# Performance work log

Measured on AMD Instinct MI355X. Metric: run time of the kernel, lower is better.

## Reference

```python
"""Hybrid bidirectional encoder trunk (1 layer) applied to two request groups with shared weights.

Inputs:  x_prompt (BATCH, SEQ, D_MODEL), x_sample (DEC_BATCH, DEC_SEQ, D_MODEL), plus weights.
Outputs: (y_prompt (BATCH, SEQ, D_MODEL), y_sample (DEC_BATCH, DEC_SEQ, D_MODEL)).

Per layer: RMSNorm -> one combined input projection whose columns feed
  branch A: bidirectional S5 diagonal complex state-space layer (associative scan) + GLU to D_MODEL,
  branch B: bidirectional HGRN2 gated linear recurrence with state expansion (chunkwise) + per-head RMSNorm,
            swish output gate, projection to D_MODEL,
  per-channel sigmoid gates (from the same projection) merge the two branches, one output projection,
  residual add; RMSNorm -> PEER product-key single-neuron expert retrieval -> residual add.
Final RMSNorm. 16 learned meta tokens are prepended and dropped from the outputs.
"""
import math
import jax, jax.numpy as jnp
from jax import lax
import numpy as np

D_MODEL = 1024
BATCH = 1
SEQ = 16384
DEPTH = 1
DEC_BATCH = 2
DEC_SEQ = 16384

N_META = 16
EPS = 1e-6
S5_WIDTH = D_MODEL // 2
S5_GROUP = 16
S5_GROUPS = S5_WIDTH // S5_GROUP
S5_STATE = 64
S5_DT_MIN = 0.001
S5_DT_MAX = 0.1
HG_WIDTH = D_MODEL // 2
HG_HEAD_DIM = 128
HG_HEADS = HG_WIDTH // HG_HEAD_DIM
HG_CHUNK = 64
HG_PAD = HG_CHUNK - N_META
PEER_HEADS = 8
PEER_KEYS = 128
PEER_EXPERTS = PEER_KEYS * PEER_KEYS
PEER_QDIM = 256
PEER_HALF = PEER_QDIM // 2
PEER_TOPK = 16
PEER_BLOCK = 256
IN_SIZES = (S5_WIDTH, HG_WIDTH, HG_WIDTH, HG_WIDTH, HG_WIDTH, HG_WIDTH, D_MODEL, D_MODEL)
IN_COLS = S5_WIDTH + 5 * HG_WIDTH + 2 * D_MODEL


def rmsnorm(x, g):
    xf = x.astype(jnp.float32)
    y = xf * lax.rsqrt(jnp.mean(xf * xf, axis=-1, keepdims=True) + EPS) * g.astype(jnp.float32)
    return y.astype(x.dtype)


def _s5_combine(e1, e2):
    a1, b1 = e1
    a2, b2 = e2
    return a1 * a2, a2 * b1 + b2


def s5_mixer(u, lam_re, lam_im, log_step, b_re, b_im, c_re, c_im, d_skip):
    bsz, t, _ = u.shape
    f32 = jnp.float32
    uf = u.astype(f32).reshape(bsz, t, S5_GROUPS, S5_GROUP)
    bu = lax.complex(jnp.einsum('gnc,btgc->btgn', b_re.astype(f32), uf),
                     jnp.einsum('gnc,btgc->btgn', b_im.astype(f32), uf))
    state = None
    for direction in (0, 1):
        lam = lax.complex(lam_re[direction].astype(f32), lam_im[direction].astype(f32))
        step = jnp.exp(log_step[direction].astype(f32))[:, None]
        lam_bar = jnp.exp(lam * step)
        x_in = bu * ((lam_bar - 1.0) / lam)
        a = jnp.broadcast_to(lam_bar, x_in.shape)
        _, xs = lax.associative_scan(_s5_combine, (a, x_in), axis=1, reverse=(direction == 1))
        state = xs if state is None else state + xs
    c_mat = lax.complex(c_re.astype(f32), c_im.astype(f32))
    y = jnp.real(jnp.einsum('gcn,btgn->btgc', c_mat, state)).reshape(bsz, t, S5_WIDTH)
    y = y + d_skip.astype(f32) * u.astype(f32)
    return y.astype(u.dtype)


def hgrn2_chunked(q, log_f, k, v):
    bsz, t, h, dk = q.shape
    dv = v.shape[-1]
    n = t // HG_CHUNK

    def to_chunks(z):
        return z.reshape(bsz, n, HG_CHUNK, h, z.shape[-1]).transpose(1, 0, 3, 2, 4)

    qc, gc, kc, vc = to_chunks(q), to_chunks(log_f), to_chunks(k), to_chunks(v)
    b = jnp.cumsum(gc, axis=3)
    b_last = b[:, :, :, -1:, :]
    q_dec = qc * jnp.exp(b)
    k_inv = kc * jnp.exp(-b)
    k_end = kc * jnp.exp(b_last - b)
    mask = jnp.tril(jnp.ones((HG_CHUNK, HG_CHUNK), dtype=bool))
    scores = jnp.where(mask, jnp.einsum('nbhtd,nbhsd->nbhts', q_dec, k_inv), 0.0)
    o_intra = jnp.einsum('nbhts,nbhsv->nbhtv', scores, vc)
    chunk_kv = jnp.einsum('nbhsd,nbhsv->nbhdv', k_end, vc)
    decay = jnp.exp(b_last[:, :, :, 0, :])

    def step(s_prev, xs):
        q_d, dec, kv = xs
        o = jnp.einsum('bhtd,bhdv->bhtv', q_d, s_prev)
        return dec[..., None] * s_prev + kv, o

    s0 = jnp.zeros((bsz, h, dk, dv), jnp.float32)
    _, o_inter = lax.scan(step, s0, (q_dec, decay, chunk_kv))
    o = o_intra + o_inter
    return o.transpose(1, 0, 3, 2, 4).reshape(bsz, t, h, dv)


def hgrn2_mixer(q_pre, f_fwd, f_bwd, i_in, lb, norm_g):
    bsz, t, _ = q_pre.shape

    def heads(z):
        return z.astype(jnp.float32).reshape(bsz, t, HG_HEADS, HG_HEAD_DIM)

    def pad(z):
        return jnp.pad(z, ((0, 0), (HG_PAD, 0), (0, 0), (0, 0)))

    def flip(z):
        return jnp.flip(z, axis=1)

    q = pad(jax.nn.silu(heads(q_pre)))
    v = pad(heads(i_in))
    lbh = lb.astype(jnp.float32).reshape(HG_HEADS, HG_HEAD_DIM)
    o = None
    for direction, f_pre in enumerate((f_fwd, f_bwd)):
        g = lbh + (1.0 - lbh) * jax.nn.sigmoid(heads(f_pre))
        log_f = pad(jnp.log(g))
        k = pad(1.0 - g)
        if direction == 0:
            od = hgrn2_chunked(q, log_f, k, v)
        else:
            od = flip(hgrn2_chunked(flip(q), flip(log_f), flip(k), flip(v)))
        o = od if o is None else o + od
    o = o[:, HG_PAD:]
    o = o * lax.rsqrt(jnp.mean(o * o, axis=-1, keepdims=True) + EPS)
    return o.reshape(bsz, t, HG_WIDTH) * norm_g.astype(jnp.float32)


def peer(h, w_q, keys, u_tab, v_tab):
    bsz, t, d = h.shape
    flat = h.reshape(-1, d)
    n = flat.shape[0]
    nblk = -(-n // PEER_BLOCK)
    flat = jnp.pad(flat, ((0, nblk * PEER_BLOCK - n), (0, 0))).reshape(nblk, PEER_BLOCK, d)

    def block(hb):
        q = (hb @ w_q).reshape(PEER_BLOCK, PEER_HEADS, 2, PEER_HALF)
        s = jnp.einsum('nhpd,hpkd->nhpk', q, keys).astype(jnp.float32)
        s_top, i_top = lax.top_k(s, PEER_TOPK)
        cand = s_top[:, :, 0, :, None] + s_top[:, :, 1, None, :]
        c_top, c_idx = lax.top_k(cand.reshape(PEER_BLOCK, PEER_HEADS, PEER_TOPK * PEER_TOPK), PEER_TOPK)
        i1 = jnp.take_along_axis(i_top[:, :, 0], c_idx // PEER_TOPK, axis=-1)
        i2 = jnp.take_along_axis(i_top[:, :, 1], c_idx % PEER_TOPK, axis=-1)
        expert = i1 * PEER_KEYS + i2
        gate = jax.nn.softmax(c_top, axis=-1)
        act = jax.nn.gelu(jnp.einsum('nd,nhkd->nhk', hb, u_tab[expert]).astype(jnp.float32), approximate=False)
        return jnp.einsum('nhk,nhkd->nd', (gate * act).astype(hb.dtype), v_tab[expert])

    out = lax.map(block, flat).reshape(-1, d)[:n]
    return out.reshape(bsz, t, d)


def encoder(x, meta, norm1_g, w_in, s5_lam_re, s5_lam_im, s5_log_step, s5_b_re, s5_b_im,
            s5_c_re, s5_c_im, s5_d, w_glu, hg_lb, hg_norm_g, w_hg_out, w_out, norm2_g,
            peer_wq, peer_keys, peer_u, peer_v, final_g):
    bsz = x.shape[0]
    meta_b = jnp.broadcast_to(meta.astype(x.dtype)[None], (bsz, N_META, D_MODEL))
    hs = jnp.concatenate([meta_b, x], axis=1)
    lbs = jnp.cumsum(jax.nn.softmax(hg_lb.astype(jnp.float32), axis=0), axis=0)
    split_at = [int(c) for c in np.cumsum(IN_SIZES)[:-1]]
    for l in range(DEPTH):
        h = rmsnorm(hs, norm1_g[l])
        z = h @ w_in[l]
        u_s5, q_pre, f_fwd, f_bwd, i_in, o_gate, gate_a, gate_b = jnp.split(z, split_at, axis=-1)
        y_s5 = s5_mixer(u_s5, s5_lam_re[l], s5_lam_im[l], s5_log_step[l], s5_b_re[l], s5_b_im[l],
                        s5_c_re[l], s5_c_im[l], s5_d[l])
        ga, gb = jnp.split(jax.nn.gelu(y_s5, approximate=False) @ w_glu[l], 2, axis=-1)
        y_a = ga * jax.nn.sigmoid(gb)
        y_hg = hgrn2_mixer(q_pre, f_fwd, f_bwd, i_in, lbs[l], hg_norm_g[l]) * jax.nn.silu(o_gate.astype(jnp.float32))
        y_b = y_hg.astype(hs.dtype) @ w_hg_out[l]
        mixed = jax.nn.sigmoid(gate_a) * y_a + jax.nn.sigmoid(gate_b) * y_b
        hs = hs + mixed @ w_out[l]
        hs = hs + peer(rmsnorm(hs, norm2_g[l]), peer_wq[l], peer_keys[l], peer_u[l], peer_v[l])
    return rmsnorm(hs, final_g)[:, N_META:]


def setup_inputs(seed: int = 0) -> dict:
    key = jax.random.key(seed)
    ks = jax.random.split(key, 26)
    f32 = jnp.float32

    def nrm(k, shape, s):
        return jax.random.normal(k, shape, f32) * s

    lam_shape = (DEPTH, 2, S5_GROUPS, S5_STATE)
    n_idx = jnp.arange(S5_STATE, dtype=f32)
    log_lo, log_hi = math.log(S5_DT_MIN), math.log(S5_DT_MAX)
    return {
        "x_prompt": nrm(ks[0], (BATCH, SEQ, D_MODEL), 1.0),
        "x_sample": nrm(ks[1], (DEC_BATCH, DEC_SEQ, D_MODEL), 1.0),
        "meta": nrm(ks[2], (N_META, D_MODEL), 1.0),
        "norm1_g": 1.0 + nrm(ks[3], (DEPTH, D_MODEL), 0.01),
        "w_in": nrm(ks[4], (DEPTH, D_MODEL, IN_COLS), D_MODEL ** -0.5),
        "s5_lam_re": -0.5 + nrm(ks[5], lam_shape, 0.01),
        "s5_lam_im": math.pi * n_idx + nrm(ks[6], lam_shape, 0.01),
        "s5_log_step": log_lo + jax.random.uniform(ks[7], (DEPTH, 2, S5_GROUPS), f32) * (log_hi - log_lo),
        "s5_b_re": nrm(ks[8], (DEPTH, S5_GROUPS, S5_STATE, S5_GROUP), (2 * S5_GROUP) ** -0.5),
        "s5_b_im": nrm(ks[9], (DEPTH, S5_GROUPS, S5_STATE, S5_GROUP), (2 * S5_GROUP) ** -0.5),
        "s5_c_re": nrm(ks[10], (DEPTH, S5_GROUPS, S5_GROUP, S5_STATE), S5_STATE ** -0.5),
        "s5_c_im": nrm(ks[11], (DEPTH, S5_GROUPS, S5_GROUP, S5_STATE), S5_STATE ** -0.5),
        "s5_d": nrm(ks[12], (DEPTH, S5_WIDTH), 1.0),
        "w_glu": nrm(ks[13], (DEPTH, S5_WIDTH, 2 * D_MODEL), S5_WIDTH ** -0.5),
        "hg_lb": nrm(ks[14], (DEPTH + 1, HG_WIDTH), 0.1),
        "hg_norm_g": 1.0 + nrm(ks[15], (DEPTH, HG_WIDTH), 0.01),
        "w_hg_out": nrm(ks[16], (DEPTH, HG_WIDTH, D_MODEL), HG_WIDTH ** -0.5),
        "w_out": nrm(ks[17], (DEPTH, D_MODEL, D_MODEL), D_MODEL ** -0.5),
        "norm2_g": 1.0 + nrm(ks[18], (DEPTH, D_MODEL), 0.01),
        "peer_wq": nrm(ks[19], (DEPTH, D_MODEL, PEER_HEADS * PEER_QDIM), D_MODEL ** -0.5),
        "peer_keys": nrm(ks[20], (DEPTH, PEER_HEADS, 2, PEER_KEYS, PEER_HALF), PEER_HALF ** -0.5),
        "peer_u": nrm(ks[21], (DEPTH, PEER_EXPERTS, D_MODEL), D_MODEL ** -0.5),
        "peer_v": nrm(ks[22], (DEPTH, PEER_EXPERTS, D_MODEL), 0.2),
        "final_g": 1.0 + nrm(ks[23], (D_MODEL,), 0.01),
    }


def reference(x_prompt, x_sample, meta, norm1_g, w_in, s5_lam_re, s5_lam_im, s5_log_step, s5_b_re,
              s5_b_im, s5_c_re, s5_c_im, s5_d, w_glu, hg_lb, hg_norm_g, w_hg_out, w_out, norm2_g,
              peer_wq, peer_keys, peer_u, peer_v, final_g):
    y_prompt = encoder(x_prompt, meta, norm1_g, w_in, s5_lam_re, s5_lam_im, s5_log_step, s5_b_re,
                       s5_b_im, s5_c_re, s5_c_im, s5_d, w_glu, hg_lb, hg_norm_g, w_hg_out, w_out,
                       norm2_g, peer_wq, peer_keys, peer_u, peer_v, final_g)
    y_sample = encoder(x_sample, meta, norm1_g, w_in, s5_lam_re, s5_lam_im, s5_log_step, s5_b_re,
                       s5_b_im, s5_c_re, s5_c_im, s5_d, w_glu, hg_lb, hg_norm_g, w_hg_out, w_out,
                       norm2_g, peer_wq, peer_keys, peer_u, peer_v, final_g)
    return (y_prompt, y_sample)
```

## Files before the change

kernel.hip:

```cpp
#include <hip/hip_runtime.h>
#include <hip/hip_cooperative_groups.h>
#include <cstdio>
#include <cstdint>
#include <cmath>
namespace cg = cooperative_groups;

typedef unsigned short u16;
typedef __attribute__((ext_vector_type(8))) short bf16x8;
typedef __attribute__((ext_vector_type(16))) float f32x16;

#define MFMA32(a, b, c) __builtin_amdgcn_mfma_f32_32x32x16_bf16((a), (b), (c), 0, 0, 0)
#define ROWMAP(r, lane) (((r) & 3) + 8 * ((r) >> 2) + 4 * ((lane) >> 5))

constexpr int TP = 16448;
constexpr int NP = 3 * TP;
constexpr int NCH = 257;
constexpr int NCHT = 771;
constexpr int NR = 49152;
constexpr int ZLD = 2560;
constexpr int NTHR = 512;
constexpr int VSM = 64512;
constexpr int SMEM_BYTES = 256 * 264 * 2;

constexpr size_t OFF_WIN = 0;
constexpr size_t OFF_WGLU = OFF_WIN + 5120ull * 1024 * 2;
constexpr size_t OFF_WHG = OFF_WGLU + 2048ull * 512 * 2;
constexpr size_t OFF_WOUT = OFF_WHG + 1024ull * 512 * 2;
constexpr size_t OFF_WQ = OFF_WOUT + 1024ull * 1024 * 2;
constexpr size_t OFF_KEYS = OFF_WQ + 2048ull * 1024 * 2;
constexpr size_t OFF_H = OFF_KEYS + 16ull * 128 * 128 * 2;
constexpr size_t OFF_ZA = OFF_H + (size_t)NP * 1024 * 2;
constexpr size_t OFF_KV = OFF_ZA + (size_t)NP * 2560 * 2;
constexpr size_t OFF_DEC = OFF_KV + 8ull * 257 * 16384 * 2;
constexpr size_t OFF_YHG = OFF_DEC + 8ull * 257 * 128 * 4;
constexpr size_t OFF_CNT = OFF_YHG + (size_t)NP * 512 * 2;
constexpr size_t WS_TOTAL = OFF_CNT + 256;
constexpr size_t O2_PW = 0;
constexpr size_t O2_COEF = O2_PW + 32ull * 2 * 65 * 64 * 8;
constexpr size_t O2_KTAB = O2_COEF + 32ull * 2 * 64 * 8;
constexpr size_t O2_MCAT = O2_KTAB + 32ull * 2 * 64 * 256 * 4;
constexpr size_t O2_QM = O2_MCAT + 32ull * 1024 * 1280 * 2;
constexpr size_t O2_E = O2_QM + 32ull * 256 * 1024 * 2;
constexpr size_t O2_CARRY = O2_E + 32ull * 771 * 256 * 4;
constexpr size_t O2_YS5 = O2_CARRY + 32ull * 771 * 256 * 2;
constexpr size_t O2_TOTAL = O2_YS5 + (size_t)NP * 512 * 2;
static_assert(WS_TOTAL <= 536870912ull, "ws too big");
static_assert(O2_TOTAL <= 201326592ull, "out scratch too big");

struct Params {
  const float* in[24];
  float* out;
  char* ws;
};


__device__ __forceinline__ int tid_() { int v = threadIdx.x; asm volatile("" : "+v"(v)); return v; }
__device__ __forceinline__ int bid_() { int v = blockIdx.x; asm volatile("" : "+s"(v)); return v; }
#define IDX_DECL const int tidx_ = tid_(); const int bidx_ = bid_(); (void)tidx_; (void)bidx_;
typedef __attribute__((ext_vector_type(2))) __bf16 bf16v2_t;
typedef __attribute__((ext_vector_type(2))) float f32v2_t;
__device__ __forceinline__ u16 f2bf(float f) { return __builtin_bit_cast(u16, (__bf16)f); }
__device__ __forceinline__ float bf2f(u16 h) { return __uint_as_float(((unsigned)h) << 16); }
__device__ __forceinline__ unsigned pack2(float a, float b) { f32v2_t v = {a, b}; return __builtin_bit_cast(unsigned, __builtin_convertvector(v, bf16v2_t)); }
__device__ __forceinline__ float lo2f(unsigned u) { return __uint_as_float(u << 16); }
__device__ __forceinline__ float hi2f(unsigned u) { return __uint_as_float(u & 0xFFFF0000u); }
__device__ __forceinline__ float sigm(float x) { return __builtin_amdgcn_rcpf(1.f + __expf(-x)); }
__device__ __forceinline__ float silu(float x) { return x * __builtin_amdgcn_rcpf(1.f + __expf(-x)); }
__device__ __forceinline__ float gelu(float x) { return 0.5f * x * (1.f + erff(x * 0.70710678118654752f)); }
__device__ __forceinline__ const float* xrow(const Params& p, int r) {
  return (r < 16384) ? (p.in[0] + (size_t)r * 1024) : (p.in[1] + (size_t)(r - 16384) * 1024);
}
__device__ __forceinline__ float wsum(float v) {
  v += __shfl_xor(v, 1); v += __shfl_xor(v, 2); v += __shfl_xor(v, 4);
  v += __shfl_xor(v, 8); v += __shfl_xor(v, 16); v += __shfl_xor(v, 32);
  return v;
}
__device__ __forceinline__ void ins16(float (&a)[16], float v) {
#pragma unroll
  for (int j = 0; j < 16; j++) { float hi = fmaxf(a[j], v); v = fminf(a[j], v); a[j] = hi; }
}
__device__ __forceinline__ uint4 zero4() { return make_uint4(0u, 0u, 0u, 0u); }


__device__ __forceinline__ bool xcd_tile(int it, int MT, int NT, int& mt, int& nt) {
  IDX_DECL
  constexpr int MH = 4;
  const int x = bidx_ & 7, lb = bidx_ >> 3, nb = gridDim.x >> 3;
  const int L = lb + it * nb;
  const int per = NT * MH;
  const int jr = L / per, q = L - jr * per;
  const int r = x + 8 * jr;
  mt = r * MH + (q % MH); nt = q / MH;
  return r * MH < MT;
}

template <class LA, class LB>
__device__ __forceinline__ void gemm_main(f32x16 (&acc)[2][2], const int K, LA la, LB lb, char* smem, const int tid) {
  u16* sA = (u16*)smem;
  u16* sB = sA + 128 * 72;
  const int lane = tid & 63, w = tid >> 6, wm = w >> 1, wn = w & 1;
#pragma unroll
  for (int i = 0; i < 2; i++)
#pragma unroll
    for (int j = 0; j < 2; j++)
#pragma unroll
      for (int r = 0; r < 16; r++) acc[i][j][r] = 0.f;
  uint4 ra[4], rb[4];
#pragma unroll
  for (int i = 0; i < 4; i++) {
    const int id = tid + 256 * i;
    ra[i] = la(id >> 3, (id & 7) * 8);
    rb[i] = lb(id >> 3, (id & 7) * 8);
  }
  for (int k0 = 0; k0 < K; k0 += 64) {
    __syncthreads();
#pragma unroll
    for (int i = 0; i < 4; i++) {
      const int id = tid + 256 * i;
      const int r = id >> 3, kc = (id & 7) * 8;
      *(uint4*)&sA[r * 72 + kc] = ra[i];
      *(uint4*)&sB[r * 72 + kc] = rb[i];
    }
    __syncthreads();
    if (k0 + 64 < K) {
#pragma unroll
      for (int i = 0; i < 4; i++) {
        const int id = tid + 256 * i;
        ra[i] = la(id >> 3, k0 + 64 + (id & 7) * 8);
        rb[i] = lb(id >> 3, k0 + 64 + (id & 7) * 8);
      }
    }
#pragma unroll
    for (int kk = 0; kk < 4; kk++) {
      const int ko = kk * 16 + 8 * (lane >> 5);
      const bf16x8 a0 = *(const bf16x8*)&sA[(64 * wm + (lane & 31)) * 72 + ko];
      const bf16x8 a1 = *(const bf16x8*)&sA[(64 * wm + 32 + (lane & 31)) * 72 + ko];
      const bf16x8 b0 = *(const bf16x8*)&sB[(64 * wn + (lane & 31)) * 72 + ko];
      const bf16x8 b1 = *(const bf16x8*)&sB[(64 * wn + 32 + (lane & 31)) * 72 + ko];
      acc[0][0] = MFMA32(a0, b0, acc[0][0]);
      acc[0][1] = MFMA32(a0, b1, acc[0][1]);
      acc[1][0] = MFMA32(a1, b0, acc[1][0]);
      acc[1][1] = MFMA32(a1, b1, acc[1][1]);
    }
  }
}


typedef __attribute__((ext_vector_type(4))) float f32x4;
__device__ __forceinline__ int lds_byte(int r, int c) {
  const int st = (r >> 4) * 2 + (c >> 5), ob = (r & 15) * 64 + (c & 31) * 2;
  return st * 1024 + (ob ^ (((ob >> 9) & 1) << 5));
}
__device__ __forceinline__ void stage_rc(int b, int& R, int& C) {
  const int st = b >> 10, sb = b & 1023, swz = sb ^ (((sb >> 9) & 1) << 5);
  R = (st >> 1) * 16 + (swz >> 6);
  C = (st & 1) * 32 + ((swz & 63) >> 1);
}
#define WAIT_V0() asm volatile("s_waitcnt vmcnt(0)" ::: "memory")
template <class PA, class PB>
__device__ __forceinline__ void gemm512(f32x4 (&acc)[8][4], const int K, PA pa, PB pb, char* smem, const int tid) {
  constexpr int TILE_B = 256 * 64 * 2, STAGE_B = 2 * TILE_B;
  const int wid = tid >> 6, lane = tid & 63, wr = wid >> 2, wc = wid & 3, fr = lane & 15, fq = lane >> 4;
  int sR[4], sC[4];
#pragma unroll
  for (int i = 0; i < 4; i++) stage_rc(wid * 1024 + i * 8192 + lane * 16, sR[i], sC[i]);
#pragma unroll
  for (int m = 0; m < 8; m++)
#pragma unroll
    for (int n = 0; n < 4; n++) { acc[m][n][0] = 0.f; acc[m][n][1] = 0.f; acc[m][n][2] = 0.f; acc[m][n][3] = 0.f; }
#define GLDS_STAGE(buf, kt)                                                                                   \
  _Pragma("unroll") for (int i = 0; i < 4; i++) {                                                             \
    __builtin_amdgcn_global_load_lds((const unsigned*)pa(sR[i], (kt) * 64 + sC[i]),                           \
                                     (unsigned*)(smem + (buf) * STAGE_B + wid * 1024 + i * 8192), 16, 0, 0);  \
    __builtin_amdgcn_global_load_lds((const unsigned*)pb(sR[i], (kt) * 64 + sC[i]),                           \
                                     (unsigned*)(smem + (buf) * STAGE_B + TILE_B + wid * 1024 + i * 8192), 16, 0, 0); \
// ... 661 lines not shown
        }
      }
    }
#pragma unroll
    for (int i = 0; i < 2; i++)
#pragma unroll
      for (int r = 0; r < 16; r++) {
        float s2 = o[i][r] * o[i][r];
        s2 += __shfl_xor(s2, 1); s2 += __shfl_xor(s2, 2); s2 += __shfl_xor(s2, 4);
        s2 += __shfl_xor(s2, 8); s2 += __shfl_xor(s2, 16);
        if ((lane & 31) == 0) part[w * 64 + 32 * i + ROWMAP(r, lane)] = s2;
      }
    __syncthreads();
    const int vcol = h * 128 + 32 * w + (lane & 31);
    const float gn = ng[vcol];
#pragma unroll
    for (int i = 0; i < 2; i++)
#pragma unroll
      for (int r = 0; r < 16; r++) {
        const int tt = 32 * i + ROWMAP(r, lane);
        const float ms = (part[tt] + part[64 + tt] + part[128 + tt] + part[192 + tt]) * (1.f / 128.f);
        YHG[(row0 + tt) * 512 + vcol] = f2bf(o[i][r] * rsqrtf(ms + 1e-6f) * gn);
      }
  }
}

__device__ __forceinline__ void ph_g2(const Params& p, char* smem) {
  IDX_DECL
  const u16* A = (const u16*)((char*)p.out + O2_YS5);
  const u16* W = (const u16*)(p.ws + OFF_WGLU);
  const u16* ZB = (const u16*)(p.ws + OFF_ZA);
  u16* MIX = (u16*)(p.ws + OFF_H);
  const int tid = tidx_;
  u16* Ct = (u16*)smem;
  for (int tile = bidx_; tile < (NR / 256) * 8; tile += gridDim.x) {
    const int mt = tile >> 3, nt = tile & 7;
    const int m0 = prow(mt * 256), n0 = nt * 256;
    f32x4 acc[8][4];
    const u16* Ab = A + (size_t)m0 * 512;
    const u16* Bb = W + (size_t)n0 * 512;
    auto pa = [&](int r, int k) -> const u16* { return Ab + (r * 512 + k); };
    auto pb = [&](int r, int k) -> const u16* { return Bb + (r * 512 + k); };
    gemm512(acc, 512, pa, pb, smem, tid);
    EPI_DECL
    STAGE512(Ct, v_)
    __syncthreads();
    const int cb = n0 >> 1;
#pragma unroll 2
    for (int q = 0; q < 8; q++) {
      const int id = te + 512 * q, row = id >> 4, oc = (id & 15) * 8;
      const size_t gm = (size_t)(m0 + row);
      const u16* cp = &Ct[row * 264 + (oc >> 4) * 32 + (oc & 15)];
      const uint4 ga = *(const uint4*)cp, gb = *(const uint4*)(cp + 16);
      const uint4 sg = *(const uint4*)(ZB + gm * 2048 + cb + oc);
      uint4 o;
      o.x = pack2(lo2f(sg.x) * lo2f(ga.x) * sigm(lo2f(gb.x)), hi2f(sg.x) * hi2f(ga.x) * sigm(hi2f(gb.x)));
      o.y = pack2(lo2f(sg.y) * lo2f(ga.y) * sigm(lo2f(gb.y)), hi2f(sg.y) * hi2f(ga.y) * sigm(hi2f(gb.y)));
      o.z = pack2(lo2f(sg.z) * lo2f(ga.z) * sigm(lo2f(gb.z)), hi2f(sg.z) * hi2f(ga.z) * sigm(hi2f(gb.z)));
      o.w = pack2(lo2f(sg.w) * lo2f(ga.w) * sigm(lo2f(gb.w)), hi2f(sg.w) * hi2f(ga.w) * sigm(hi2f(gb.w)));
      *(uint4*)(MIX + gm * 1024 + cb + oc) = o;
    }
  }
}

__device__ __forceinline__ void ph_g3(const Params& p, char* smem) {
  IDX_DECL
  const u16* A = (const u16*)(p.ws + OFF_YHG);
  const u16* W = (const u16*)(p.ws + OFF_WHG);
  const u16* ZB = (const u16*)(p.ws + OFF_ZA);
  u16* MIX = (u16*)(p.ws + OFF_H);
  const int tid = tidx_;
  u16* Ct = (u16*)smem;
  for (int tile = bidx_; tile < (NR / 256) * 4; tile += gridDim.x) {
    const int mt = tile >> 2, nt = tile & 3;
    const int m0 = prow(mt * 256), n0 = nt * 256;
    f32x4 acc[8][4];
    const u16* Ab = A + (size_t)m0 * 512;
    const u16* Bb = W + (size_t)n0 * 512;
    auto pa = [&](int r, int k) -> const u16* { return Ab + (r * 512 + k); };
    auto pb = [&](int r, int k) -> const u16* { return Bb + (r * 512 + k); };
    gemm512(acc, 512, pa, pb, smem, tid);
    EPI_DECL
    STAGE512(Ct, v_)
    __syncthreads();
#pragma unroll 2
    for (int q = 0; q < 16; q++) {
      const int id = te + 512 * q, row = id >> 5, c8 = (id & 31) * 8;
      const size_t gm = (size_t)(m0 + row);
      const int col = n0 + c8;
      uint4* dst = (uint4*)(MIX + gm * 1024 + col);
      *dst = fma8v(*dst, *(const uint4*)(ZB + gm * 2048 + 1024 + col), *(const uint4*)&Ct[row * 264 + c8]);
    }
  }
}

__device__ __forceinline__ void ph_g4(const Params& p, char* smem) {
  IDX_DECL
  const u16* A = (const u16*)(p.ws + OFF_H);
  const u16* W = (const u16*)(p.ws + OFF_WOUT);
  const int tid = tidx_;
  u16* Ct = (u16*)smem;
  for (int tile = bidx_; tile < (NR / 256) * 4; tile += gridDim.x) {
    const int mt = tile >> 2, nt = tile & 3;
    const int r0 = mt * 256, m0 = prow(r0), n0 = nt * 256;
    f32x4 acc[8][4];
    const u16* Ab = A + (size_t)m0 * 1024;
    const u16* Bb = W + (size_t)n0 * 1024;
    auto pa = [&](int r, int k) -> const u16* { return Ab + (r * 1024 + k); };
    auto pb = [&](int r, int k) -> const u16* { return Bb + (r * 1024 + k); };
    gemm512(acc, 1024, pa, pb, smem, tid);
    EPI_DECL
    STAGE512(Ct, v_)
    __syncthreads();
    const float* xb = xrow(p, r0);
#pragma unroll 4
    for (int q = 0; q < 16; q++) {
      const int id = te + 512 * q, row = id >> 5, c8 = (id & 31) * 8;
      const uint4 c = *(const uint4*)&Ct[row * 264 + c8];
      const float4 xa = *(const float4*)(xb + (size_t)row * 1024 + n0 + c8);
      const float4 xc = *(const float4*)(xb + (size_t)row * 1024 + n0 + c8 + 4);
      float* o = p.out + (size_t)(r0 + row) * 1024 + n0 + c8;
      *(float4*)o = make_float4(xa.x + lo2f(c.x), xa.y + hi2f(c.x), xa.z + lo2f(c.y), xa.w + hi2f(c.y));
      *(float4*)(o + 4) = make_float4(xc.x + lo2f(c.z), xc.y + hi2f(c.z), xc.z + lo2f(c.w), xc.w + hi2f(c.w));
    }
  }
}

__device__ __forceinline__ void ph_norm2(const Params& p) {
  IDX_DECL
  const int lane = tidx_ & 63;
  const int gw = (bidx_ * NTHR + tidx_) >> 6, nw = gridDim.x * (NTHR / 64);
  u16* H2 = (u16*)(p.ws + OFF_ZA);
  const float* g = p.in[18];
  const float4 g0 = ((const float4*)g)[2 * lane], g1 = ((const float4*)g)[2 * lane + 1];
  const float4 g2 = ((const float4*)g)[128 + 2 * lane], g3 = ((const float4*)g)[128 + 2 * lane + 1];
  for (int P = gw; P < NR; P += nw) {
    uint4* dst = (uint4*)(H2 + (size_t)P * 1024);
    const float* src = p.out + (size_t)P * 1024;
    const float4 v0 = ((const float4*)src)[2 * lane], v1 = ((const float4*)src)[2 * lane + 1];
    const float4 v2 = ((const float4*)src)[128 + 2 * lane], v3 = ((const float4*)src)[128 + 2 * lane + 1];
    float ss = v0.x * v0.x + v0.y * v0.y + v0.z * v0.z + v0.w * v0.w + v1.x * v1.x + v1.y * v1.y + v1.z * v1.z + v1.w * v1.w +
               v2.x * v2.x + v2.y * v2.y + v2.z * v2.z + v2.w * v2.w + v3.x * v3.x + v3.y * v3.y + v3.z * v3.z + v3.w * v3.w;
    ss = wsum(ss);
    const float rs = rsqrtf(ss * (1.f / 1024.f) + 1e-6f);
    uint4 o0, o1;
    o0.x = pack2(v0.x * rs * g0.x, v0.y * rs * g0.y); o0.y = pack2(v0.z * rs * g0.z, v0.w * rs * g0.w);
    o0.z = pack2(v1.x * rs * g1.x, v1.y * rs * g1.y); o0.w = pack2(v1.z * rs * g1.z, v1.w * rs * g1.w);
    o1.x = pack2(v2.x * rs * g2.x, v2.y * rs * g2.y); o1.y = pack2(v2.z * rs * g2.z, v2.w * rs * g2.w);
    o1.z = pack2(v3.x * rs * g3.x, v3.y * rs * g3.y); o1.w = pack2(v3.z * rs * g3.z, v3.w * rs * g3.w);
    dst[lane] = o0; dst[64 + lane] = o1;
  }
}

__device__ __forceinline__ void ph_peer_q(const Params& p, char* smem0) {
  IDX_DECL
  char* smem = smem0 + (tidx_ >> 8) * VSM;
  const u16* H2 = (const u16*)(p.ws + OFF_ZA);
  const u16* W = (const u16*)(p.ws + OFF_WQ);
  const u16* KY = (const u16*)(p.ws + OFF_KEYS);
  float* TK = (float*)(p.ws + OFF_YHG);
  u16* Qs = (u16*)smem;
  float* Sc = (float*)smem;
  const int tid = tidx_ & 255, lane = tid & 63, w = tid >> 6, wm = w >> 1, wn = w & 1;
  const int vbid = bidx_ * 2 + (tidx_ >> 8), vgrid = gridDim.x * 2;
  for (int tile0 = 0; tile0 < 384 * 16; tile0 += vgrid) {
    const int tile = min(tile0 + vbid, 384 * 16 - 1);
    const int ch = tile / (384 * 8), rem = tile - ch * (384 * 8);
    const int mt = rem >> 3, hp = ch * 8 + (rem & 7);
    const int m0 = mt * 128, n0 = hp * 128;
    f32x16 acc[2][2];
    auto la = [&](int r, int k) -> uint4 { return *(const uint4*)(H2 + (size_t)(m0 + r) * 1024 + k); };
    auto lb = [&](int r, int k) -> uint4 { return *(const uint4*)(W + (size_t)(n0 + r) * 1024 + k); };
    gemm_main(acc, 1024, la, lb, smem, tid);
    __syncthreads();
#pragma unroll
    for (int i = 0; i < 2; i++)
#pragma unroll
      for (int j = 0; j < 2; j++)
#pragma unroll
        for (int r = 0; r < 16; r++) {
          const int row = 64 * wm + 32 * i + ROWMAP(r, lane), col = 64 * wn + 32 * j + (lane & 31);
          Qs[row * 136 + col] = f2bf(acc[i][j][r]);
        }
    __syncthreads();
#pragma unroll
    for (int i = 0; i < 2; i++)
#pragma unroll
      for (int j = 0; j < 2; j++)
#pragma unroll
        for (int r = 0; r < 16; r++) acc[i][j][r] = 0.f;
    const u16* kb = KY + (size_t)hp * 16384;
#pragma unroll
    for (int kk = 0; kk < 8; kk++) {
      const int ko = kk * 16 + 8 * (lane >> 5);
      const bf16x8 a0 = *(const bf16x8*)&Qs[(64 * wm + (lane & 31)) * 136 + ko];
      const bf16x8 a1 = *(const bf16x8*)&Qs[(64 * wm + 32 + (lane & 31)) * 136 + ko];
      const bf16x8 b0 = *(const bf16x8*)(kb + (64 * wn + (lane & 31)) * 128 + ko);
      const bf16x8 b1 = *(const bf16x8*)(kb + (64 * wn + 32 + (lane & 31)) * 128 + ko);
      acc[0][0] = MFMA32(a0, b0, acc[0][0]);
      acc[0][1] = MFMA32(a0, b1, acc[0][1]);
      acc[1][0] = MFMA32(a1, b0, acc[1][0]);
      acc[1][1] = MFMA32(a1, b1, acc[1][1]);
    }
    __syncthreads();
    float a[16];
#pragma unroll
    for (int i = 0; i < 16; i++) a[i] = -INFINITY;
    const int row = tid >> 1, hf = tid & 1;
    for (int round = 0; round < 2; round++) {
      if (wn == round) {
#pragma unroll
        for (int i = 0; i < 2; i++)
#pragma unroll
          for (int j = 0; j < 2; j++)
#pragma unroll
            for (int r = 0; r < 16; r++)
              Sc[(64 * wm + 32 * i + ROWMAP(r, lane)) * 65 + 32 * j + (lane & 31)] = acc[i][j][r];
      }
      __syncthreads();
#pragma unroll 4
      for (int kk = 0; kk < 32; kk++) {
        const int key = hf * 32 + kk;
        const float v = Sc[row * 65 + key];
        const unsigned u = (__float_as_uint(v) & ~127u) | (unsigned)(127 - (round * 64 + key));
        ins16(a, __uint_as_float(u));
      }
      __syncthreads();
    }
    float b[16];
#pragma unroll
    for (int i = 0; i < 16; i++) b[i] = __shfl_xor(a[i], 1);
#pragma unroll
    for (int i = 0; i < 16; i++) ins16(a, b[i]);
    float* dst = TK + ((size_t)(m0 + row) * 16 + hp) * 16 + hf * 8;
    float4 o0, o1;
    o0.x = hf ? a[8] : a[0]; o0.y = hf ? a[9] : a[1]; o0.z = hf ? a[10] : a[2]; o0.w = hf ? a[11] : a[3];
    o1.x = hf ? a[12] : a[4]; o1.y = hf ? a[13] : a[5]; o1.z = hf ? a[14] : a[6]; o1.w = hf ? a[15] : a[7];
    ((float4*)dst)[0] = o0; ((float4*)dst)[1] = o1;
  }
}

typedef __attribute__((ext_vector_type(2))) __bf16 bf16x2_t;
__device__ __forceinline__ float dot2bf(unsigned a, unsigned b, float c) {
  return __builtin_amdgcn_fdot2_f32_bf16(__builtin_bit_cast(bf16x2_t, a), __builtin_bit_cast(bf16x2_t, b), c, false);
}
__device__ __forceinline__ float dot8bf(const uint4 a, const uint4 b, float c) {
  c = dot2bf(a.x, b.x, c); c = dot2bf(a.y, b.y, c); c = dot2bf(a.z, b.z, c); c = dot2bf(a.w, b.w, c);
  return c;
}
__device__ __forceinline__ void wave_sync() {
  __builtin_amdgcn_fence(__ATOMIC_RELEASE, "wavefront");
  __builtin_amdgcn_wave_barrier();
  __builtin_amdgcn_fence(__ATOMIC_ACQUIRE, "wavefront");
}
__device__ __forceinline__ void fma8(float (&acc)[16], int o, const uint4 v, float w) {
  acc[o + 0] += w * lo2f(v.x); acc[o + 1] += w * hi2f(v.x); acc[o + 2] += w * lo2f(v.y); acc[o + 3] += w * hi2f(v.y);
  acc[o + 4] += w * lo2f(v.z); acc[o + 5] += w * hi2f(v.z); acc[o + 6] += w * lo2f(v.w); acc[o + 7] += w * hi2f(v.w);
}

__device__ __forceinline__ void ph_peer_final(const Params& p, char* smem) {
  IDX_DECL
  const u16* H2 = (const u16*)(p.ws + OFF_ZA);
  const float* TK = (const float*)(p.ws + OFF_YHG);
  const unsigned char* U8 = (const unsigned char*)(p.ws + OFF_KV);
  const unsigned char* V8 = U8 + (size_t)16384 * 1024;
  const float* SU = (const float*)(V8 + (size_t)16384 * 1024);
  const float* SV = SU + 16384;
  const float* fg = p.in[23];
  const int tid = tidx_, lane = tid & 63, w = tid >> 6;
  int* sel_e = (int*)smem + w * 512;
  float* sel_g = (float*)(smem + 16384) + w * 512;
  const float4 fg0 = ((const float4*)fg)[4 * lane], fg1 = ((const float4*)fg)[4 * lane + 1];
  const float4 fg2 = ((const float4*)fg)[4 * lane + 2], fg3 = ((const float4*)fg)[4 * lane + 3];
  const int b0 = lane & 1, b1 = (lane >> 1) & 1, b2 = (lane >> 2) & 1;
  unsigned* cnt = (unsigned*)(p.ws + OFF_CNT);
  __syncthreads();
  for (;;) {
    unsigned g0 = 0;
    if (lane == 0) g0 = atomicAdd(cnt, 1u);
    const int grp = (int)__builtin_amdgcn_readfirstlane(g0);
    if (grp >= NR / 4) break;
    const int base = grp * 4;
    wave_sync();
    if (lane < 32) {
      const int tk = lane >> 3, hh = lane & 7;
      const int token = base + tk;
      const float* t1 = TK + ((size_t)token * 16 + hh * 2) * 16;
      const float* t2 = t1 + 16;
      float s1[16], s2[16];
#pragma unroll
      for (int q = 0; q < 4; q++) {
        const float4 x = ((const float4*)t1)[q], y = ((const float4*)t2)[q];
        s1[4 * q] = x.x; s1[4 * q + 1] = x.y; s1[4 * q + 2] = x.z; s1[4 * q + 3] = x.w;
        s2[4 * q] = y.x; s2[4 * q + 1] = y.y; s2[4 * q + 2] = y.z; s2[4 * q + 3] = y.w;
      }
      float a[16];
#pragma unroll
      for (int i = 0; i < 16; i++) a[i] = -INFINITY;
#pragma unroll
      for (int i = 0; i < 16; i++)
#pragma unroll
        for (int j = 0; j < 16; j++)
          if ((i + 1) * (j + 1) <= 16) {
            const float sum = s1[i] + s2[j];
            const unsigned u = (__float_as_uint(sum) & ~255u) | (unsigned)(255 - (i * 16 + j));
            ins16(a, __uint_as_float(u));
          }
      float e[16], den = 0.f;
#pragma unroll
      for (int r = 0; r < 16; r++) { e[r] = __expf(a[r] - a[0]); den += e[r]; }
      const float inv = 1.f / den;
#pragma unroll
      for (int r = 0; r < 16; r++) {
        const int code = 255 - (int)(__float_as_uint(a[r]) & 255u);
        const int i1 = 127 - (int)(__float_as_uint(t1[code >> 4]) & 127u);
        const int i2 = 127 - (int)(__float_as_uint(t2[code & 15]) & 127u);
        sel_e[tk * 128 + hh * 16 + r] = i1 * 128 + i2;
        sel_g[tk * 128 + hh * 16 + r] = e[r] * inv;
      }
    }
    wave_sync();
#pragma unroll 1
    for (int tk = 0; tk < 4; tk++) {
      const int token = base + tk;
      const int* se = sel_e + tk * 128;
      const float* sg = sel_g + tk * 128;
      float hr[16];
      {
        const uint4 h0 = ((const uint4*)(H2 + (size_t)token * 1024))[2 * lane];
        const uint4 h1 = ((const uint4*)(H2 + (size_t)token * 1024))[2 * lane + 1];
        hr[0] = lo2f(h0.x); hr[1] = hi2f(h0.x); hr[2] = lo2f(h0.y); hr[3] = hi2f(h0.y);
        hr[4] = lo2f(h0.z); hr[5] = hi2f(h0.z); hr[6] = lo2f(h0.w); hr[7] = hi2f(h0.w);
        hr[8] = lo2f(h1.x); hr[9] = hi2f(h1.x); hr[10] = lo2f(h1.y); hr[11] = hi2f(h1.y);
        hr[12] = lo2f(h1.z); hr[13] = hi2f(h1.z); hr[14] = lo2f(h1.w); hr[15] = hi2f(h1.w);
      }
      float acc[16];
#pragma unroll
      for (int q = 0; q < 16; q++) acc[q] = 0.f;
#pragma unroll 1
      for (int sb = 0; sb < 16; sb++) {
        uint4 ua[8], va[8];
#pragma unroll
        for (int j = 0; j < 8; j++) {
          const int id = se[sb * 8 + j];
          ua[j] = ((const uint4*)(U8 + (size_t)id * 1024))[lane];
        }
#pragma unroll
        for (int j = 0; j < 8; j++) {
          const int id = se[sb * 8 + j];
          va[j] = ((const uint4*)(V8 + (size_t)id * 1024))[lane];
        }
        const int myid = se[sb * 8 + (lane & 7)];
        const float su = SU[myid], sv = SV[myid];
        float pr[8];
#pragma unroll
        for (int j = 0; j < 8; j++) pr[j] = dot16_fp8(ua[j], hr, 0.f);
        float q4[4], r2[2];
#pragma unroll
        for (int i = 0; i < 4; i++) q4[i] = (b0 ? pr[2 * i + 1] : pr[2 * i]) + __shfl_xor(b0 ? pr[2 * i] : pr[2 * i + 1], 1);
#pragma unroll
        for (int i = 0; i < 2; i++) r2[i] = (b1 ? q4[2 * i + 1] : q4[2 * i]) + __shfl_xor(b1 ? q4[2 * i] : q4[2 * i + 1], 2);
        float s = (b2 ? r2[1] : r2[0]) + __shfl_xor(b2 ? r2[0] : r2[1], 4);
        s += __shfl_xor(s, 8); s += __shfl_xor(s, 16); s += __shfl_xor(s, 32);
        const float wgt = sg[sb * 8 + (lane & 7)] * gelu(s * su) * sv;
#pragma unroll
        for (int j = 0; j < 8; j++) {
          const float wj = __uint_as_float(__builtin_amdgcn_readlane(__float_as_uint(wgt), j));
          fma16_fp8(acc, va[j], wj);
        }
      }
      float* orow = p.out + (size_t)token * 1024;
      const float4 x0 = ((const float4*)orow)[4 * lane], x1 = ((const float4*)orow)[4 * lane + 1];
      const float4 x2 = ((const float4*)orow)[4 * lane + 2], x3 = ((const float4*)orow)[4 * lane + 3];
      acc[0] += x0.x; acc[1] += x0.y; acc[2] += x0.z; acc[3] += x0.w;
      acc[4] += x1.x; acc[5] += x1.y; acc[6] += x1.z; acc[7] += x1.w;
      acc[8] += x2.x; acc[9] += x2.y; acc[10] += x2.z; acc[11] += x2.w;
      acc[12] += x3.x; acc[13] += x3.y; acc[14] += x3.z; acc[15] += x3.w;
      float ss = 0.f;
#pragma unroll
      for (int q = 0; q < 16; q++) ss += acc[q] * acc[q];
      ss = wsum(ss);
      const float rs = rsqrtf(ss * (1.f / 1024.f) + 1e-6f);
      ((float4*)orow)[4 * lane] = make_float4(acc[0] * rs * fg0.x, acc[1] * rs * fg0.y, acc[2] * rs * fg0.z, acc[3] * rs * fg0.w);
      ((float4*)orow)[4 * lane + 1] = make_float4(acc[4] * rs * fg1.x, acc[5] * rs * fg1.y, acc[6] * rs * fg1.z, acc[7] * rs * fg1.w);
      ((float4*)orow)[4 * lane + 2] = make_float4(acc[8] * rs * fg2.x, acc[9] * rs * fg2.y, acc[10] * rs * fg2.z, acc[11] * rs * fg2.w);
      ((float4*)orow)[4 * lane + 3] = make_float4(acc[12] * rs * fg3.x, acc[13] * rs * fg3.y, acc[14] * rs * fg3.z, acc[15] * rs * fg3.w);
    }
  }
}

__global__ void __launch_bounds__(512, 2) mega(Params p) {
// ... 75 lines not shown
```

Measured before the change: 4.871 ms.

## Move PEER query projection to 256x256 block tiles with 16x16x32 MFMA key scoring

Result: faster. 4.749 ms (-2.5%).

```diff
diff --git a/kernel.hip b/kernel.hip
--- a/kernel.hip
+++ b/kernel.hip
@@ -20,7 +20,7 @@
 constexpr int ZLD = 2560;
 constexpr int NTHR = 512;
 constexpr int VSM = 64512;
-constexpr int SMEM_BYTES = 256 * 264 * 2;
+constexpr int SMEM_BYTES = 2 * 256 * 136 * 2;
 
 constexpr size_t OFF_WIN = 0;
 constexpr size_t OFF_WGLU = OFF_WIN + 5120ull * 1024 * 2;
@@ -988,91 +988,94 @@
   }
 }
 
-__device__ __forceinline__ void ph_peer_q(const Params& p, char* smem0) {
-  IDX_DECL
-  char* smem = smem0 + (tidx_ >> 8) * VSM;
+__device__ __forceinline__ void ph_peer_q(const Params& p, char* smem) {
+  IDX_DECL
   const u16* H2 = (const u16*)(p.ws + OFF_ZA);
   const u16* W = (const u16*)(p.ws + OFF_WQ);
   const u16* KY = (const u16*)(p.ws + OFF_KEYS);
   float* TK = (float*)(p.ws + OFF_YHG);
-  u16* Qs = (u16*)smem;
+  u16* Ct = (u16*)smem;
   float* Sc = (float*)smem;
-  const int tid = tidx_ & 255, lane = tid & 63, w = tid >> 6, wm = w >> 1, wn = w & 1;
-  const int vbid = bidx_ * 2 + (tidx_ >> 8), vgrid = gridDim.x * 2;
-  for (int tile0 = 0; tile0 < 384 * 16; tile0 += vgrid) {
-    const int tile = min(tile0 + vbid, 384 * 16 - 1);
-    const int ch = tile / (384 * 8), rem = tile - ch * (384 * 8);
-    const int mt = rem >> 3, hp = ch * 8 + (rem & 7);
-    const int m0 = mt * 128, n0 = hp * 128;
-    f32x16 acc[2][2];
-    auto la = [&](int r, int k) -> uint4 { return *(const uint4*)(H2 + (size_t)(m0 + r) * 1024 + k); };
-    auto lb = [&](int r, int k) -> uint4 { return *(const uint4*)(W + (size_t)(n0 + r) * 1024 + k); };
-    gemm_main(acc, 1024, la, lb, smem, tid);
+  const int tid = tidx_;
+  for (int tile = bidx_; tile < 192 * 8; tile += gridDim.x) {
+    const int ch = tile / (192 * 4), rem = tile - ch * (192 * 4);
+    const int mt = rem >> 2, h = ch * 4 + (rem & 3);
+    const int m0 = mt * 256, n0 = h * 256;
+    f32x4 acc[8][4];
+    const u16* Ab = H2 + (size_t)m0 * 1024;
+    const u16* Bb = W + (size_t)n0 * 1024;
+    auto pa = [&](int r, int k) -> const u16* { return Ab + (r * 1024 + k); };
+    auto pb = [&](int r, int k) -> const u16* { return Bb + (r * 1024 + k); };
+    gemm512(acc, 1024, pa, pb, smem, tid);
+    EPI_DECL
+#pragma unroll
+    for (int m = 0; m < 8; m++) {
+#pragma unroll
+      for (int n = 0; n < 4; n++)
+#pragma unroll
+        for (int j = 0; j < 4; j++)
+          Ct[(ewc >> 1) * (256 * 136) + (128 * ewr + 16 * m + 4 * efq + j) * 136 + (ewc & 1) * 64 + 16 * n + efr] = f2bf(acc[m][n][j]);
+      __builtin_amdgcn_sched_barrier(0);
+    }
     __syncthreads();
-#pragma unroll
-    for (int i = 0; i < 2; i++)
-#pragma unroll
-      for (int j = 0; j < 2; j++)
-#pragma unroll
-        for (int r = 0; r < 16; r++) {
-          const int row = 64 * wm + 32 * i + ROWMAP(r, lane), col = 64 * wn + 32 * j + (lane & 31);
-          Qs[row * 136 + col] = f2bf(acc[i][j][r]);
-        }
-    __syncthreads();
-#pragma unroll
-    for (int i = 0; i < 2; i++)
-#pragma unroll
-      for (int j = 0; j < 2; j++)
-#pragma unroll
-        for (int r = 0; r < 16; r++) acc[i][j][r] = 0.f;
-    const u16* kb = KY + (size_t)hp * 16384;
-#pragma unroll
-    for (int kk = 0; kk < 8; kk++) {
-      const int ko = kk * 16 + 8 * (lane >> 5);
-      const bf16x8 a0 = *(const bf16x8*)&Qs[(64 * wm + (lane & 31)) * 136 + ko];
-      const bf16x8 a1 = *(const bf16x8*)&Qs[(64 * wm + 32 + (lane & 31)) * 136 + ko];
-      const bf16x8 b0 = *(const bf16x8*)(kb + (64 * wn + (lane & 31)) * 128 + ko);
-      const bf16x8 b1 = *(const bf16x8*)(kb + (64 * wn + 32 + (lane & 31)) * 128 + ko);
-      acc[0][0] = MFMA32(a0, b0, acc[0][0]);
-      acc[0][1] = MFMA32(a0, b1, acc[0][1]);
-      acc[1][0] = MFMA32(a1, b0, acc[1][0]);
-      acc[1][1] = MFMA32(a1, b1, acc[1][1]);
-    }
-    __syncthreads();
-    float a[16];
-#pragma unroll
-    for (int i = 0; i < 16; i++) a[i] = -INFINITY;
-    const int row = tid >> 1, hf = tid & 1;
-    for (int round = 0; round < 2; round++) {
-      if (wn == round) {
-#pragma unroll
-        for (int i = 0; i < 2; i++)
-#pragma unroll
-          for (int j = 0; j < 2; j++)
-#pragma unroll
-            for (int r = 0; r < 16; r++)
-              Sc[(64 * wm + 32 * i + ROWMAP(r, lane)) * 65 + 32 * j + (lane & 31)] = acc[i][j][r];
+    const int row = te >> 1, hf = te & 1;
+#pragma unroll 1
+    for (int pp = 0; pp < 2; pp++) {
+      f32x4 sc[8][2];
+#pragma unroll
+      for (int m = 0; m < 8; m++)
+#pragma unroll
+        for (int n = 0; n < 2; n++) { sc[m][n][0] = 0.f; sc[m][n][1] = 0.f; sc[m][n][2] = 0.f; sc[m][n][3] = 0.f; }
+      const u16* kb = KY + (size_t)(h * 2 + pp) * 16384;
+      const u16* qh = Ct + pp * (256 * 136);
+#pragma unroll
+      for (int ks = 0; ks < 4; ks++) {
+        bf16x8 Bf[2];
+#pragma unroll
+        for (int n = 0; n < 2; n++) Bf[n] = *(const bf16x8*)(kb + (32 * ewc + 16 * n + efr) * 128 + ks * 32 + efq * 8);
+#pragma unroll
+        for (int m = 0; m < 8; m++) {
+          const bf16x8 At = *(const bf16x8*)&qh[(128 * ewr + 16 * m + efr) * 136 + ks * 32 + efq * 8];
+#pragma unroll
+          for (int n = 0; n < 2; n++) sc[m][n] = __builtin_amdgcn_mfma_f32_16x16x32_bf16(At, Bf[n], sc[m][n], 0, 0, 0);
+        }
       }
       __syncthreads();
+      float a[16];
+#pragma unroll
+      for (int i = 0; i < 16; i++) a[i] = -INFINITY;
+#pragma unroll 1
+      for (int half = 0; half < 2; half++) {
+        if ((ewc >> 1) == half) {
+#pragma unroll
+          for (int m = 0; m < 8; m++)
+#pragma unroll
+            for (int n = 0; n < 2; n++)
+#pragma unroll
+              for (int j = 0; j < 4; j++)
+                Sc[(128 * ewr + 16 * m + 4 * efq + j) * 65 + (ewc & 1) * 32 + 16 * n + efr] = sc[m][n][j];
+        }
+        __syncthreads();
 #pragma unroll 4
-      for (int kk = 0; kk < 32; kk++) {
-        const int key = hf * 32 + kk;
-        const float v = Sc[row * 65 + key];
-        const unsigned u = (__float_as_uint(v) & ~127u) | (unsigned)(127 - (round * 64 + key));
-        ins16(a, __uint_as_float(u));
-      }
-      __syncthreads();
-    }
-    float b[16];
-#pragma unroll
-    for (int i = 0; i < 16; i++) b[i] = __shfl_xor(a[i], 1);
-#pragma unroll
-    for (int i = 0; i < 16; i++) ins16(a, b[i]);
-    float* dst = TK + ((size_t)(m0 + row) * 16 + hp) * 16 + hf * 8;
-    float4 o0, o1;
-    o0.x = hf ? a[8] : a[0]; o0.y = hf ? a[9] : a[1]; o0.z = hf ? a[10] : a[2]; o0.w = hf ? a[11] : a[3];
-    o1.x = hf ? a[12] : a[4]; o1.y = hf ? a[13] : a[5]; o1.z = hf ? a[14] : a[6]; o1.w = hf ? a[15] : a[7];
-    ((float4*)dst)[0] = o0; ((float4*)dst)[1] = o1;
+        for (int kk = 0; kk < 32; kk++) {
+          const int key = hf * 32 + kk;
+          const float v = Sc[row * 65 + key];
+          const unsigned u = (__float_as_uint(v) & ~127u) | (unsigned)(127 - (half * 64 + key));
+          ins16(a, __uint_as_float(u));
+        }
+        __syncthreads();
+      }
+      float b[16];
+#pragma unroll
+      for (int i = 0; i < 16; i++) b[i] = __shfl_xor(a[i], 1);
+#pragma unroll
+      for (int i = 0; i < 16; i++) ins16(a, b[i]);
+      float* dst = TK + ((size_t)(m0 + row) * 16 + h * 2 + pp) * 16 + hf * 8;
+      float4 o0, o1;
+      o0.x = hf ? a[8] : a[0]; o0.y = hf ? a[9] : a[1]; o0.z = hf ? a[10] : a[2]; o0.w = hf ? a[11] : a[3];
+      o1.x = hf ? a[12] : a[4]; o1.y = hf ? a[13] : a[5]; o1.z = hf ? a[14] : a[6]; o1.w = hf ? a[15] : a[7];
+      ((float4*)dst)[0] = o0; ((float4*)dst)[1] = o1;
+    }
   }
 }
 
```
